# Performance work log

Hardware: AMD Instinct MI355X
Metric: run time of the kernel (lower is better)

## Reference

```python
"""One hybrid decoder layer (Hymba-style parallel head groups, DeepNorm post-LN).

Inputs: x (BATCH, SEQ, D_MODEL) float32 plus per-layer parameters stacked on a leading DEPTH axis.
Output: (BATCH, SEQ, D_MODEL).

Per layer:
  proj = x @ w_in + b_in   (single combined projection; columns partitioned among head groups)
  group A: LongNet-style dilated causal attention, mixture over (window, dilation) in
           {(128,1),(512,4),(2048,16)}; each pattern uses keys at distances 0, d, 2d, ..., window,
           gathered by stride; per-head outputs combined with weights = softmax denominators
  group B: causal sliding-window (128) grouped-query attention with learned per-head sinks
  both groups: rotary positions (theta 10000, full head dim) on q/k; per-group RMSNorm;
  concatenation over groups -> w_out
  x <- LayerNorm(alpha * x + mixer(x));  x <- LayerNorm(alpha * x + SwiGLU(x))
"""
import math
import jax, jax.numpy as jnp
from jax import lax
import numpy as np

D_MODEL = 2048
BATCH = 1
SEQ = 16384
DEPTH = 1

MIX_WIDTH = D_MODEL
A_HEAD_DIM = 128
A_WIDTH = MIX_WIDTH // 2
A_HEADS = A_WIDTH // A_HEAD_DIM
A_PATTERNS = ((128, 1), (512, 4), (2048, 16))
B_HEAD_DIM = 64
B_WIDTH = MIX_WIDTH - A_WIDTH
B_HEADS = B_WIDTH // B_HEAD_DIM
B_KV_HEADS = 2
B_GROUP = B_HEADS // B_KV_HEADS
B_KV_WIDTH = B_KV_HEADS * B_HEAD_DIM
B_WINDOW = 128
IN_WIDTH = 3 * A_WIDTH + B_WIDTH + 2 * B_KV_WIDTH
FF_MULTIPLE = 256
D_FF = ((8 * D_MODEL + 3 * FF_MULTIPLE - 1) // (3 * FF_MULTIPLE)) * FF_MULTIPLE
BLOCK = 128
ROPE_THETA = 10000.0
ALPHA = (2 * DEPTH) ** 0.25
BETA = (8 * DEPTH) ** -0.25
LN_EPS = 1e-5
RMS_EPS = 1e-6


def layer_norm(x, g, b):
    xf = x.astype(jnp.float32)
    mu = xf.mean(-1, keepdims=True)
    var = jnp.square(xf - mu).mean(-1, keepdims=True)
    return ((xf - mu) * lax.rsqrt(var + LN_EPS) * g + b).astype(x.dtype)


def rms_norm(x, g):
    xf = x.astype(jnp.float32)
    return xf * lax.rsqrt(jnp.square(xf).mean(-1, keepdims=True) + RMS_EPS) * g


def rope(x, pos):
    half = x.shape[-1] // 2
    inv_freq = ROPE_THETA ** (-jnp.arange(half, dtype=jnp.float32) / half)
    ang = pos.astype(jnp.float32)[:, None] * inv_freq[None, :]
    cos = jnp.cos(ang)[None, :, None, :]
    sin = jnp.sin(ang)[None, :, None, :]
    x1 = x[..., :half].astype(jnp.float32)
    x2 = x[..., half:].astype(jnp.float32)
    return jnp.concatenate([x1 * cos - x2 * sin, x2 * cos + x1 * sin], axis=-1).astype(x.dtype)


def banded_attention(q, k, v, max_dist):
    """Causal banded attention in blocks of BLOCK queries.
    q (N, L, KV, G, D); k, v (N, L, KV, D); L a multiple of BLOCK; max_dist <= BLOCK.
    Query at m attends keys at m - max_dist .. m. Returns (o, mx, l):
    o (N, L, KV, G, D) normalised by its own denominator, row max mx and denominator l (N, L, KV, G), f32."""
    N, L, KV, G, D = q.shape
    nb = L // BLOCK
    qb = (q * (1.0 / math.sqrt(D))).reshape(N, nb, BLOCK, KV, G, D)

    def with_prev(t):
        t = t.reshape(N, nb, BLOCK, KV, D)
        prev = jnp.pad(t, ((0, 0), (1, 0), (0, 0), (0, 0), (0, 0)))[:, :-1]
        return jnp.concatenate([prev, t], axis=2)

    kk = with_prev(k)
    vv = with_prev(v)
    s = jnp.einsum('nbqkgd,nbskd->nbkgqs', qb, kk, preferred_element_type=jnp.float32)
    qi = jnp.arange(BLOCK)[:, None]
    kj = jnp.arange(2 * BLOCK)[None, :]
    dist = qi + BLOCK - kj
    band = (dist >= 0) & (dist <= max_dist)
    key_pos = jnp.arange(nb)[:, None] * BLOCK + jnp.arange(2 * BLOCK)[None, :] - BLOCK
    valid = band[None, :, :] & (key_pos >= 0)[:, None, :]
    s = jnp.where(valid[None, :, None, None], s, -jnp.inf)
    mx = s.max(-1)
    p = jnp.exp(s - mx[..., None])
    l = p.sum(-1)
    o = jnp.einsum('nbkgqs,nbskd->nbqkgd', p, vv.astype(jnp.float32))
    mx = jnp.moveaxis(mx, -1, 2)
    l = jnp.moveaxis(l, -1, 2)
    o = o / l[..., None]
    return (o.reshape(N, L, KV, G, D), mx.reshape(N, L, KV, G), l.reshape(N, L, KV, G))


def dilated_mixture_attention(q, k, v):
    """LongNet mixture of dilations, causal. q, k, v (B, S, H, D) -> (B, S, H, D) f32.
    Pattern (w, d): keys at distances 0, d, ..., w from the query, gathered by stride d
    (position t = m*d + r lives in residue class r at index m), then a band of w/d+1 keys."""
    B, S, H, D = q.shape
    outs, maxes, dens = [], [], []
    for window, dil in A_PATTERNS:
        L = S // dil
        Lp = -(-L // BLOCK) * BLOCK

        def stride_gather(t):
            t = jnp.swapaxes(t.reshape(B, L, dil, H, D), 1, 2).reshape(B * dil, L, H, D)
            return jnp.pad(t, ((0, 0), (0, Lp - L), (0, 0), (0, 0)))

        def unstride(t):
            t = t[:, :L, :, 0]
            t = t.reshape((B, dil, L) + t.shape[2:])
            return jnp.swapaxes(t, 1, 2).reshape((B, S) + t.shape[3:])

        o, mx, l = banded_attention(stride_gather(q)[:, :, :, None], stride_gather(k),
                                    stride_gather(v), window // dil)
        outs.append(unstride(o))
        maxes.append(unstride(mx))
        dens.append(unstride(l))
    o = jnp.stack(outs)
    mx = jnp.stack(maxes)
    l = jnp.stack(dens)
    w = l * jnp.exp(mx - mx.max(0))
    return (w[..., None] * o).sum(0) / w.sum(0)[..., None]


def sink_window_attention(q, k, v, sinks):
    """Sliding-window GQA with per-head sinks. q (B,S,KV,G,D), k,v (B,S,KV,D), sinks (KV*G,)."""
    o, mx, l = banded_attention(q, k, v, B_WINDOW - 1)
    sink = sinks.astype(jnp.float32).reshape(B_KV_HEADS, B_GROUP)
    m_all = jnp.maximum(mx, sink)
    num = l * jnp.exp(mx - m_all)
    return o * (num / (num + jnp.exp(sink - m_all)))[..., None]


def token_mixer(x, w_in, b_in, sinks, g_mix_a, g_mix_b, w_out):
    B, S, _ = x.shape
    pos = jnp.arange(S)
    proj = jnp.einsum('bsd,de->bse', x, w_in) + b_in
    cuts = [A_WIDTH, 2 * A_WIDTH, 3 * A_WIDTH, 3 * A_WIDTH + B_WIDTH, 3 * A_WIDTH + B_WIDTH + B_KV_WIDTH]
    qa, ka, va, qb, kb, vb = jnp.split(proj, cuts, axis=-1)
    qa = rope(qa.reshape(B, S, A_HEADS, A_HEAD_DIM), pos)
    ka = rope(ka.reshape(B, S, A_HEADS, A_HEAD_DIM), pos)
    va = va.reshape(B, S, A_HEADS, A_HEAD_DIM)
    ya = dilated_mixture_attention(qa, ka, va).reshape(B, S, A_WIDTH)
    qb = rope(qb.reshape(B, S, B_HEADS, B_HEAD_DIM), pos).reshape(B, S, B_KV_HEADS, B_GROUP, B_HEAD_DIM)
    kb = rope(kb.reshape(B, S, B_KV_HEADS, B_HEAD_DIM), pos)
    vb = vb.reshape(B, S, B_KV_HEADS, B_HEAD_DIM)
    yb = sink_window_attention(qb, kb, vb, sinks).reshape(B, S, B_WIDTH)
    y = jnp.concatenate([rms_norm(ya, g_mix_a), rms_norm(yb, g_mix_b)], axis=-1).astype(x.dtype)
    return jnp.einsum('bse,ed->bsd', y, w_out)


def swiglu(x, w_up, w_down):
    gate, up = jnp.split(jnp.einsum('bsd,df->bsf', x, w_up), 2, axis=-1)
    return jnp.einsum('bsf,fd->bsd', jax.nn.silu(gate) * up, w_down)


def setup_inputs(seed: int = 0) -> dict:
    key = jax.random.key(seed)
    ks = jax.random.split(key, 14)
    f32 = jnp.float32
    x = jax.random.normal(ks[0], (BATCH, SEQ, D_MODEL), f32)
    col_scale = jnp.asarray(np.concatenate([
        np.ones(2 * A_WIDTH, np.float32), np.full(A_WIDTH, BETA, np.float32),
        np.ones(B_WIDTH + B_KV_WIDTH, np.float32), np.full(B_KV_WIDTH, BETA, np.float32)]))
    w_in = jax.random.normal(ks[1], (DEPTH, D_MODEL, IN_WIDTH), f32) * (D_MODEL ** -0.5) * col_scale
    b_in = 0.02 * jax.random.normal(ks[2], (DEPTH, IN_WIDTH), f32)
    sinks = 0.5 * jax.random.normal(ks[3], (DEPTH, B_HEADS), f32)
    g_mix_a = 1.0 + 0.02 * jax.random.normal(ks[4], (DEPTH, A_WIDTH), f32)
    g_mix_b = 1.0 + 0.02 * jax.random.normal(ks[5], (DEPTH, B_WIDTH), f32)
    w_out = jax.random.normal(ks[6], (DEPTH, MIX_WIDTH, D_MODEL), f32) * (MIX_WIDTH ** -0.5) * BETA
    ln1_g = 1.0 + 0.02 * jax.random.normal(ks[7], (DEPTH, D_MODEL), f32)
    ln1_b = 0.02 * jax.random.normal(ks[8], (DEPTH, D_MODEL), f32)
    w_up = jax.random.normal(ks[9], (DEPTH, D_MODEL, 2 * D_FF), f32) * (D_MODEL ** -0.5) * BETA
    w_down = jax.random.normal(ks[10], (DEPTH, D_FF, D_MODEL), f32) * (D_FF ** -0.5) * BETA
    ln2_g = 1.0 + 0.02 * jax.random.normal(ks[11], (DEPTH, D_MODEL), f32)
    ln2_b = 0.02 * jax.random.normal(ks[12], (DEPTH, D_MODEL), f32)
    return {"x": x, "w_in": w_in, "b_in": b_in, "sinks": sinks, "g_mix_a": g_mix_a,
            "g_mix_b": g_mix_b, "w_out": w_out, "ln1_g": ln1_g, "ln1_b": ln1_b,
            "w_up": w_up, "w_down": w_down, "ln2_g": ln2_g, "ln2_b": ln2_b}


def reference(x, w_in, b_in, sinks, g_mix_a, g_mix_b, w_out, ln1_g, ln1_b, w_up, w_down, ln2_g, ln2_b):
    for i in range(DEPTH):
        mix = token_mixer(x, w_in[i], b_in[i], sinks[i], g_mix_a[i], g_mix_b[i], w_out[i])
        x = layer_norm(ALPHA * x + mix, ln1_g[i], ln1_b[i])
        x = layer_norm(ALPHA * x + swiglu(x, w_up[i], w_down[i]), ln2_g[i], ln2_b[i])
    return x
```

## Files before the change

kernel.hip:

```cpp
#include <hip/hip_runtime.h>
#include <hip/hip_cooperative_groups.h>
#include <cstdio>
#include <cstdint>
#include <cmath>
namespace pg8 {
#define PG8_LAS __attribute__((address_space(3)))
typedef unsigned short bf16_t;
typedef short bf16x8 __attribute__((ext_vector_type(8)));
typedef float f32x4 __attribute__((ext_vector_type(4)));
typedef unsigned u32x4 __attribute__((ext_vector_type(4)));
constexpr int BM = 256, BK = 64, HALF = 128, HTB = HALF * BK * 2  , STAGE_BYTES = 8 * HTB, NXCD = 8, WGM = 8;

__host__ __device__ __forceinline__ int lds_byte(int r, int c) { const int st = (r >> 4) * 2 + (c >> 5), rr = r & 15, cc = c & 31, ob = rr * 64 + cc * 2; return st * 1024 + (ob ^ (((ob >> 9) & 1) << 5)); }
__host__ __device__ __forceinline__ void stage_rc(int b, int& R, int& C) { const int st = b / 1024, sb = b % 1024, swz = sb ^ (((sb >> 9) & 1) << 5); R = (st >> 1) * 16 + swz / 64; C = (st & 1) * 32 + (swz % 64) / 2; }
__host__ __device__ __forceinline__ int perm32(int rho) { const int n = rho >> 4, i = rho & 15; return 8 * (i >> 2) + 4 * n + (i & 3); }

struct Unit { int pm, pn; };
struct Gemm { const bf16_t* A; const bf16_t* Bt; int M, N, K; };

struct StaticOrder {
    int nM, nN, nwg, G, c;
    __host__ __device__ void init(int M, int N, int G_, int c_) { nM = M / BM; nN = N / BM; nwg = nM * nN; G = G_; c = c_; }
    __host__ __device__ bool next(int i, Unit& u) const {
        const long L = (long)i * G + c; if (L >= nwg) return false;
        int wgid = (int)L; { const int q = nwg / NXCD, r = nwg % NXCD, xcd = wgid % NXCD, off = wgid / NXCD; wgid = (xcd < r ? xcd * (q + 1) : r * (q + 1) + (xcd - r) * q) + off; }
        const int nig = WGM * nN, gid = wgid / nig, fm = gid * WGM, gsz = (nM - fm) < WGM ? (nM - fm) : WGM;
        u.pm = fm + ((wgid % nig) % gsz); u.pn = (wgid % nig) / gsz; return true;
    }
    __device__ __forceinline__ void a_ready(const Unit&) const {}
    __device__ __forceinline__ void done(const Unit&) const {}
};

__device__ __forceinline__ unsigned cvt_pk_bf16(float lo, float hi) { unsigned r; asm volatile("v_cvt_pk_bf16_f32 %0, %1, %2" : "=v"(r) : "v"(lo), "v"(hi)); return r; }
struct EpiProj {
    static constexpr bool PERM = true, AFTER_DRAIN = false, HAS_MID = false;
    bf16_t* O; int ldc; const float* bias; const float *cosA, *sinA, *cosB, *sinB;
    __device__ __forceinline__ void mid(f32x4 (&)[2][2][4][2], const Unit&, int, int) const {}
    __device__ __forceinline__ void operator()(const f32x4 (&acc)[2][2][4][2], const Unit& u, int wr, int wc, int fr, int fq) const {
        typedef unsigned u32x2 __attribute__((ext_vector_type(2)));
        const int row0 = u.pm * BM + wr * 64 + fr;
#pragma unroll
        for (int bj = 0; bj < 2; ++bj) {
            const int colt = u.pn * BM + bj * HALF; int l0, l1, tst = 0, toff = 0; const float *ct = nullptr, *st = nullptr;
            if (colt < 2048) { const int jj = 4 * wc + fq; l0 = colt + 4 * jj; l1 = l0 + 64; ct = cosA; st = sinA; tst = 64; toff = 4 * jj; }
            else if (colt >= 3072 && colt < 4224) { const int jj = 4 * (wc & 1) + fq; l0 = colt + (wc >> 1) * 64 + 4 * jj; l1 = l0 + 32; ct = cosB; st = sinB; tst = 32; toff = 4 * jj; }
            else { l0 = colt + wc * 32 + 8 * fq; l1 = l0 + 4; }
            const f32x4 b0 = *(const f32x4*)(bias + l0), b1 = *(const f32x4*)(bias + l1);
#pragma unroll
            for (int ai = 0; ai < 2; ++ai)
#pragma unroll
                for (int m = 0; m < 4; ++m) { const int row = row0 + ai * HALF + m * 16; const f32x4 v0 = acc[ai][bj][m][0] + b0, v1 = acc[ai][bj][m][1] + b1; f32x4 o0 = v0, o1 = v1;
                    if (ct) { const f32x4 cv = *(const f32x4*)(ct + (size_t)row * tst + toff), sv = *(const f32x4*)(st + (size_t)row * tst + toff); o0 = v0 * cv - v1 * sv; o1 = v1 * cv + v0 * sv; }
                    bf16_t* rowp = O + (size_t)row * ldc; u32x2 w0, w1; w0.x = cvt_pk_bf16(o0[0], o0[1]); w0.y = cvt_pk_bf16(o0[2], o0[3]); w1.x = cvt_pk_bf16(o1[0], o1[1]); w1.y = cvt_pk_bf16(o1[2], o1[3]);
                    *(u32x2*)(rowp + l0) = w0; *(u32x2*)(rowp + l1) = w1; }
        }
    }
};
struct EpiRes {
    static constexpr bool PERM = false, AFTER_DRAIN = false, HAS_MID = false;
    __device__ __forceinline__ void mid(f32x4 (&)[2][2][4][2], const Unit&, int, int) const {}
    const float* base; float* out; int ldc; float alpha;
    __device__ __forceinline__ void operator()(const f32x4 (&acc)[2][2][4][2], const Unit& u, int wr, int wc, int fr, int fq) const {
        const int col0 = u.pn * BM + wc * 32 + 4 * fq;
#pragma unroll
        for (int ai = 0; ai < 2; ++ai)
#pragma unroll
            for (int m = 0; m < 4; ++m) { const size_t off = (size_t)(u.pm * BM + ai * HALF + wr * 64 + m * 16 + fr) * ldc + col0;
#pragma unroll
                for (int bj = 0; bj < 2; ++bj)
#pragma unroll
                    for (int n = 0; n < 2; ++n) { const f32x4 bs = *(const f32x4*)(base + off + bj * HALF + n * 16);
                        *(f32x4*)(out + off + bj * HALF + n * 16) = bs * alpha + acc[ai][bj][m][n]; } }
    }
};
struct EpiResRms {
    static constexpr bool PERM = false, AFTER_DRAIN = false, HAS_MID = true;
    const float* base; float* out; int ldc; float alpha; const float* ssq; int mid_t; float inv_n, eps;
    __device__ __forceinline__ void mid(f32x4 (&acc)[2][2][4][2], const Unit& u, int wr, int fr) const {
#pragma unroll
        for (int ai = 0; ai < 2; ++ai)
#pragma unroll
            for (int m = 0; m < 4; ++m) { const int row = u.pm * BM + ai * HALF + wr * 64 + m * 16 + fr; const float sa = ssq[2 * row], sb = ssq[2 * row + 1];
                const float ratio = __builtin_amdgcn_sqrtf((sb * inv_n + eps) * __builtin_amdgcn_rcpf(sa * inv_n + eps));
                asm volatile("" ::: "memory");
#pragma unroll
                for (int bj = 0; bj < 2; ++bj)
#pragma unroll
                    for (int n = 0; n < 2; ++n) acc[ai][bj][m][n] = acc[ai][bj][m][n] * ratio; }
    }
    __device__ __forceinline__ void operator()(const f32x4 (&acc)[2][2][4][2], const Unit& u, int wr, int wc, int fr, int fq) const {
        const int col0 = u.pn * BM + wc * 32 + 4 * fq;
#pragma unroll
        for (int ai = 0; ai < 2; ++ai)
#pragma unroll
            for (int m = 0; m < 4; ++m) { const int row = u.pm * BM + ai * HALF + wr * 64 + m * 16 + fr; const size_t off = (size_t)row * ldc + col0;
                const float rb = __builtin_amdgcn_rsqf(ssq[2 * row + 1] * inv_n + eps);
#pragma unroll
                for (int bj = 0; bj < 2; ++bj)
#pragma unroll
                    for (int n = 0; n < 2; ++n) { const f32x4 bs = *(const f32x4*)(base + off + bj * HALF + n * 16);
                        *(f32x4*)(out + off + bj * HALF + n * 16) = bs * alpha + acc[ai][bj][m][n] * rb; } }
    }
};
struct EpiSwiglu {
    static constexpr bool PERM = true, AFTER_DRAIN = false, HAS_MID = false;
    __device__ __forceinline__ void mid(f32x4 (&)[2][2][4][2], const Unit&, int, int) const {}
    bf16_t* O; int ldc;
    __device__ __forceinline__ void operator()(const f32x4 (&acc)[2][2][4][2], const Unit& u, int wr, int wc, int fr, int fq) const {
        const int row0 = u.pm * BM + wr * 64 + fr; const int col0 = u.pn * HALF + wc * 32 + 8 * fq;
#pragma unroll
        for (int ai = 0; ai < 2; ++ai)
#pragma unroll
            for (int m = 0; m < 4; ++m) { bf16_t* rowp = O + (size_t)(row0 + ai * HALF + m * 16) * ldc + col0;
                float hv[8];
#pragma unroll
                for (int n = 0; n < 2; ++n)
#pragma unroll
                    for (int i = 0; i < 4; ++i) { const float gt = acc[ai][0][m][n][i], up = acc[ai][1][m][n][i];
                        const float sg = __builtin_amdgcn_rcpf(1.0f + __builtin_amdgcn_exp2f(-1.44269504089f * gt));
                        hv[n * 4 + i] = gt * sg * up; }
                u32x4 w; w.x = cvt_pk_bf16(hv[0], hv[1]); w.y = cvt_pk_bf16(hv[2], hv[3]); w.z = cvt_pk_bf16(hv[4], hv[5]); w.w = cvt_pk_bf16(hv[6], hv[7]);
                *(u32x4*)rowp = w; }
    }
};

template <class Epi, class Sched, bool ALIGN_EPI = false, bool SP2 = false>
__device__ __forceinline__ void gemm_phase(PG8_LAS unsigned char* lds, const Gemm g, const Sched& S, const Epi& E) {
    int tid_ = threadIdx.x; asm volatile("" : "+v"(tid_));
    const int tid = tid_, wid = __builtin_amdgcn_readfirstlane(tid >> 6), lane = tid & 63, wr = wid >> 2, wc = wid & 3, fr = lane & 15, fq = lane >> 4;
    const int K = g.K, nt = K / BK;
    unsigned voffA[2], voffB[2];
#pragma unroll
    for (int i = 0; i < 2; ++i) { int R, C; stage_rc(tid * 16 + i * 8192, R, C); const int Rb = Epi::PERM ? ((R & ~31) + perm32(R & 31)) : R;
        voffA[i] = (unsigned)(R * K + C) * 2u; voffB[i] = (unsigned)(Rb * K + C) * 2u; }
    const size_t kstep = (size_t)(BK * 2);
    const size_t hstep = (size_t)HALF * K * 2;
    const size_t tstep = 2 * hstep;
    const unsigned ldsw = (unsigned)wid * 1024u;
    const int aoff = lds_byte(wr * 64 + fr, fq * 8), boff = lds_byte(wc * 32 + fr, fq * 8);
#define PG8_SA(b, h) (((b) * 2 + (h)) * HTB)
#define PG8_SB(b, h) ((4 + (b) * 2 + (h)) * HTB)
#define PG8_STAGE(bufoff, gbase, voff) do { _Pragma("unroll") for (int _i = 0; _i < 2; ++_i) \
        __builtin_amdgcn_global_load_lds((const unsigned*)((const char*)(gbase) + (voff)[_i]), (PG8_LAS unsigned*)(lds + (bufoff) + ldsw + _i * 8192), 16, 0, 0); } while (0)
#define PG8_LDA(dst, b, h) do { _Pragma("unroll") for (int m = 0; m < 4; ++m) _Pragma("unroll") for (int k = 0; k < 2; ++k) dst[m][k] = *(const PG8_LAS bf16x8*)(lds + PG8_SA(b, h) + aoff + m * 2048 + k * 1024); } while (0)
#define PG8_LDB(dst, b, h) do { _Pragma("unroll") for (int n = 0; n < 2; ++n) _Pragma("unroll") for (int k = 0; k < 2; ++k) dst[n][k] = *(const PG8_LAS bf16x8*)(lds + PG8_SB(b, h) + boff + n * 2048 + k * 1024); } while (0)
#define PG8_MMA(ai, bj, At, Bt) do { __builtin_amdgcn_s_setprio(1); _Pragma("unroll") for (int m = 0; m < 4; ++m) _Pragma("unroll") for (int n = 0; n < 2; ++n) _Pragma("unroll") for (int k = 0; k < 2; ++k) \
        acc[ai][bj][m][n] = __builtin_amdgcn_mfma_f32_16x16x32_bf16(Bt[n][k], At[m][k], acc[ai][bj][m][n], 0, 0, 0); __builtin_amdgcn_s_setprio(0); } while (0)
#define PG8_WAIT_V(n) asm volatile("s_waitcnt vmcnt(" #n ")" ::: "memory")
#define PG8_WAIT_L(n) asm volatile("s_waitcnt lgkmcnt(" #n ")" ::: "memory")
#define PG8_BAR __builtin_amdgcn_s_barrier()
#define PG8_SCHED __builtin_amdgcn_sched_barrier(0)
    Unit cur, nxt; int ui = 0;
    if (!S.next(0, cur)) return;
    f32x4 acc[2][2][4][2];
#pragma unroll
    for (int a = 0; a < 2; ++a)
#pragma unroll
        for (int b = 0; b < 2; ++b)
#pragma unroll
            for (int m = 0; m < 4; ++m)
#pragma unroll
                for (int n = 0; n < 2; ++n) acc[a][b][m][n] = (f32x4){0.f, 0.f, 0.f, 0.f};
    bf16x8 At[4][2], B0[2][2], B1[2][2];
    const char* cA = (const char*)g.A + (size_t)cur.pm * tstep; const char* cB = (const char*)g.Bt + (size_t)cur.pn * tstep;
    S.a_ready(cur);
    if constexpr (SP2) {
        PG8_STAGE(PG8_SB(0, 0), cB, voffB); PG8_STAGE(PG8_SB(0, 1), cB + hstep, voffB); PG8_STAGE(PG8_SA(0, 0), cA, voffA); PG8_STAGE(PG8_SA(0, 1), cA + hstep, voffA);
        if (wr == 1) PG8_BAR;
        PG8_WAIT_V(2); PG8_BAR;
        PG8_STAGE(PG8_SB(1, 0), cB + kstep, voffB); PG8_STAGE(PG8_SA(1, 0), cA + kstep, voffA); PG8_STAGE(PG8_SB(1, 1), cB + hstep + kstep, voffB);
        PG8_WAIT_V(6); PG8_BAR;
    } else {
        PG8_STAGE(PG8_SB(0, 0), cB, voffB); PG8_STAGE(PG8_SA(0, 0), cA, voffA); PG8_STAGE(PG8_SB(0, 1), cB + hstep, voffB); PG8_STAGE(PG8_SA(0, 1), cA + hstep, voffA);
        if (wr == 1) PG8_BAR;
        PG8_WAIT_V(4); PG8_BAR;
        PG8_STAGE(PG8_SB(1, 0), cB + kstep, voffB); PG8_STAGE(PG8_SA(1, 0), cA + kstep, voffA); PG8_STAGE(PG8_SB(1, 1), cB + hstep + kstep, voffB);
        PG8_WAIT_V(6); PG8_BAR;
    }
    for (;;) {
        const bool has_next = S.next(ui + 1, nxt);
        const char* nA = has_next ? (const char*)g.A + (size_t)nxt.pm * tstep : cA; const char* nB = has_next ? (const char*)g.Bt + (size_t)nxt.pn * tstep : cB;
        for (int t = 0; t < nt; t += 2) {
            const bool last = (t == nt - 2);
            const char* a1 = cA + (size_t)(t + 1) * kstep;
            const char* a2 = last ? nA : cA + (size_t)(t + 2) * kstep; const char* b2 = last ? nB : cB + (size_t)(t + 2) * kstep;
            const char* a3 = a2 + kstep; const char* b3 = b2 + kstep;
            if (last && has_next) S.a_ready(nxt);
            if constexpr (Epi::HAS_MID) { if (t == E.mid_t) E.mid(acc, cur, wr, fr); }
            if constexpr (SP2) {
            PG8_LDB(B0, 0, 0); PG8_LDB(B1, 0, 1); PG8_SCHED; PG8_LDA(At, 0, 0); PG8_STAGE(PG8_SA(1, 1), a1 + hstep, voffA);
            PG8_WAIT_V(8); PG8_WAIT_L(0); PG8_BAR; PG8_MMA(0, 0, At, B0); PG8_MMA(0, 1, At, B1); PG8_BAR; PG8_SCHED;
            PG8_LDA(At, 0, 1); PG8_STAGE(PG8_SB(0, 0), b2, voffB); PG8_STAGE(PG8_SB(0, 1), b2 + hstep, voffB); PG8_STAGE(PG8_SA(0, 0), a2, voffA);
            PG8_WAIT_V(8); PG8_WAIT_L(0); PG8_BAR; PG8_MMA(1, 0, At, B0); PG8_MMA(1, 1, At, B1); PG8_BAR; PG8_SCHED;
            PG8_LDB(B0, 1, 0); PG8_LDB(B1, 1, 1); PG8_SCHED; PG8_LDA(At, 1, 0); PG8_STAGE(PG8_SA(0, 1), a2 + hstep, voffA);
            PG8_WAIT_V(8); PG8_WAIT_L(0); PG8_BAR; PG8_MMA(0, 0, At, B0); PG8_MMA(0, 1, At, B1); PG8_BAR; PG8_SCHED;
            PG8_LDA(At, 1, 1); PG8_STAGE(PG8_SB(1, 0), b3, voffB); PG8_STAGE(PG8_SB(1, 1), b3 + hstep, voffB); PG8_STAGE(PG8_SA(1, 0), a3, voffA);
            PG8_WAIT_V(8); PG8_WAIT_L(0); PG8_BAR; PG8_MMA(1, 0, At, B0); PG8_MMA(1, 1, At, B1); PG8_BAR; PG8_SCHED;
            } else {
            PG8_LDB(B0, 0, 0); PG8_SCHED; PG8_LDA(At, 0, 0); PG8_STAGE(PG8_SA(1, 1), a1 + hstep, voffA);
            PG8_WAIT_L(8); PG8_BAR; PG8_WAIT_L(0); PG8_MMA(0, 0, At, B0); PG8_BAR; PG8_SCHED;
            PG8_LDB(B1, 0, 1); PG8_STAGE(PG8_SB(0, 0), b2, voffB);
            PG8_BAR; PG8_WAIT_L(0); PG8_MMA(0, 1, At, B1); PG8_BAR;
            PG8_LDA(At, 0, 1); PG8_STAGE(PG8_SA(0, 0), a2, voffA);
            PG8_BAR; PG8_WAIT_L(0); PG8_MMA(1, 0, At, B0); PG8_BAR; PG8_SCHED;
            PG8_STAGE(PG8_SB(0, 1), b2 + hstep, voffB);
            PG8_WAIT_V(6); PG8_BAR; PG8_MMA(1, 1, At, B1); PG8_BAR;
            PG8_LDB(B0, 1, 0); PG8_SCHED; PG8_LDA(At, 1, 0); PG8_STAGE(PG8_SA(0, 1), a2 + hstep, voffA);
            PG8_WAIT_L(8); PG8_BAR; PG8_WAIT_L(0); PG8_MMA(0, 0, At, B0); PG8_BAR; PG8_SCHED;
            PG8_LDB(B1, 1, 1); PG8_STAGE(PG8_SB(1, 0), b3, voffB);
            PG8_BAR; PG8_WAIT_L(0); PG8_MMA(0, 1, At, B1); PG8_BAR;
            PG8_LDA(At, 1, 1); PG8_STAGE(PG8_SA(1, 0), a3, voffA);
            PG8_BAR; PG8_WAIT_L(0); PG8_MMA(1, 0, At, B0); PG8_BAR; PG8_SCHED;
            PG8_STAGE(PG8_SB(1, 1), b3 + hstep, voffB);
            PG8_WAIT_V(6); PG8_BAR; PG8_MMA(1, 1, At, B1); PG8_BAR;
            }
        }
        if constexpr (ALIGN_EPI) { if (wr == 0) PG8_BAR; }
        if constexpr (!Epi::AFTER_DRAIN) { E(acc, cur, wr, wc, fr, fq); S.done(cur); }
        if (!has_next) break;
#pragma unroll
        for (int a = 0; a < 2; ++a)
#pragma unroll
            for (int b = 0; b < 2; ++b)
#pragma unroll
                for (int m = 0; m < 4; ++m)
#pragma unroll
                    for (int n = 0; n < 2; ++n) acc[a][b][m][n] = (f32x4){0.f, 0.f, 0.f, 0.f};
        cur = nxt; cA = nA; cB = nB; ++ui;
        if constexpr (ALIGN_EPI) { if (wr == 1) PG8_BAR; }
    }
    PG8_WAIT_V(0);
    if constexpr (!ALIGN_EPI) { if (wr == 0) PG8_BAR; }
    PG8_BAR;
    if constexpr (Epi::AFTER_DRAIN) { E.fused(acc, cur, wr, wc, fr, fq, lds, wid, lane); S.done(cur); }
#undef PG8_SA
#undef PG8_SB
#undef PG8_STAGE
#undef PG8_LDA
#undef PG8_LDB
#undef PG8_MMA
#undef PG8_WAIT_V
#undef PG8_WAIT_L
#undef PG8_BAR
#undef PG8_SCHED
}
}

namespace cg = cooperative_groups;
#define GAS __attribute__((address_space(1)))
#define LAS __attribute__((address_space(3)))
typedef unsigned short bf16;
typedef unsigned v4u __attribute__((ext_vector_type(4)));
typedef unsigned v2u __attribute__((ext_vector_type(2)));
typedef float f32x4 __attribute__((ext_vector_type(4)));
typedef short bf16x8 __attribute__((ext_vector_type(8)));
typedef short s16x4 __attribute__((ext_vector_type(4)));

constexpr int NWAVES = 8, NTHREADS = NWAVES * 64;
constexpr int S = 16384, DM = 2048, INW = 4352, DFF = 5632, NUP = 2 * DFF;
constexpr int QA_OFF = 0, KA_OFF = 1024, VA_OFF = 2048, QB_OFF = 3072, KB_OFF = 4096, VB_OFF = 4224;
constexpr float ALPHA = 1.189207115002721f;
constexpr float LN_EPS = 1e-5f, RMS_EPS = 1e-6f;
constexpr int LDS_BYTES = 147456;

constexpr size_t MiB = 1u << 20;
constexpr size_t WS_SSQ = 0;
constexpr size_t WS_COSA = 1 * MiB, WS_SINA = 5 * MiB, WS_COSB = 9 * MiB, WS_SINB = 11 * MiB;
constexpr size_t WS_WI = 16 * MiB, WS_WO = 33 * MiB, WS_WU = 41 * MiB, WS_WD = 85 * MiB;
constexpr size_t WS_XB = 108 * MiB;
constexpr size_t WS_PROJ = 172 * MiB;
constexpr size_t WS_Y = 308 * MiB;
constexpr size_t WS_H = 172 * MiB;
constexpr size_t WS_END = 372 * MiB;
static_assert(WS_WI + (size_t)INW * DM * 2 <= WS_WO && WS_WO + (size_t)DM * DM * 2 <= WS_WU && WS_WU + (size_t)NUP * DM * 2 <= WS_WD && WS_WD + (size_t)DM * DFF * 2 <= WS_XB, "ws map (weights)");
static_assert(WS_XB + (size_t)S * DM * 2 <= WS_PROJ && WS_PROJ + (size_t)S * INW * 2 <= WS_Y && WS_Y + (size_t)S * DM * 2 <= WS_END && WS_H + (size_t)S * DFF * 2 <= WS_END, "ws map (activations)");

__device__ __forceinline__ unsigned f2bf(float f) { unsigned u = __builtin_bit_cast(unsigned, f); return (u + 0x7fffu + ((u >> 16) & 1u)) >> 16; }
__device__ __forceinline__ unsigned pk2(float lo, float hi) { return f2bf(lo) | (f2bf(hi) << 16); }
__device__ __forceinline__ float bflo(unsigned w) { return __builtin_bit_cast(float, w << 16); }
__device__ __forceinline__ float bfhi(unsigned w) { return __builtin_bit_cast(float, w & 0xffff0000u); }
#define LDS_WAIT() asm volatile("s_waitcnt lgkmcnt(0)" ::: "memory")

__device__ __forceinline__ float wave_sum(float v) {
#pragma unroll
    for (int o = 1; o < 64; o <<= 1) v += __shfl_xor(v, o);
    return v;
}

__device__ __forceinline__ void p0_transpose_item(const float* W, int K, int N, bf16* WT, int k0, int n0, int drow0, bool perm, const float* gk, LAS float* scr, int lane) {
#pragma unroll 8
    for (int i = 0; i < 32; ++i) { const int kk = 2 * i + (lane >> 5); float w = W[(size_t)(k0 + kk) * N + n0 + (lane & 31)]; if (gk) w *= gk[k0 + kk]; scr[kk * 33 + (lane & 31)] = w; }
    LDS_WAIT(); asm volatile("" ::: "memory");
    const int c = lane & 7;
#pragma unroll
    for (int j = 0; j < 4; ++j) { const int n = (lane >> 3) + 8 * j; const LAS float* s = scr + (8 * c) * 33 + n; const int dr = drow0 + (perm ? 8 * (n >> 2) + (n & 3) : n);
        v4u o; o.x = pk2(s[0 * 33], s[1 * 33]); o.y = pk2(s[2 * 33], s[3 * 33]); o.z = pk2(s[4 * 33], s[5 * 33]); o.w = pk2(s[6 * 33], s[7 * 33]);
        *(v4u*)(WT + (size_t)dr * K + k0 + 8 * c) = o; }
    LDS_WAIT(); asm volatile("" ::: "memory");
}

struct Args { const float* in[13]; float* out; unsigned char* ws; };

__device__ __forceinline__ void phase_prologue(const Args& a, LAS unsigned char* lds, int gw, int NGW, int lane, int wave) {
    unsigned char* ws = a.ws;
    LAS float* scr = (LAS float*)(lds + wave * 16384);
    const float* w_in = a.in[1]; const float* w_out = a.in[6]; const float* w_up = a.in[9]; const float* w_down = a.in[10];
    bf16* Wi = (bf16*)(ws + WS_WI); bf16* Wo = (bf16*)(ws + WS_WO); bf16* Wu = (bf16*)(ws + WS_WU); bf16* Wd = (bf16*)(ws + WS_WD);
    constexpr int I_IN = (DM / 64) * (INW / 32), I_OUT = (DM / 64) * (DM / 32), I_UP = (DM / 64) * (NUP / 32), I_DN = (DFF / 64) * (DM / 32);
    constexpr int NITEMS = I_IN + I_OUT + I_UP + I_DN;
    for (int it = gw; it < NITEMS; it += NGW) {
        int r = it;
        if (r < I_IN) { const int nb = INW / 32, kb = r / nb, n0 = (r % nb) * 32; int dr = n0; bool pm = false;
            if (n0 < 2048) { const int d0 = n0 & 127; dr = (n0 & ~127) + 2 * (d0 & 63) + 4 * (d0 >> 6); pm = true; }
            else if (n0 >= QB_OFF && n0 < VB_OFF) { const int d0 = n0 & 63; dr = (n0 & ~63) + 4 * (d0 >> 5); pm = true; }
            p0_transpose_item(w_in, DM, INW, Wi, kb * 64, n0, dr, pm, nullptr, scr, lane); continue; } r -= I_IN;
        if (r < I_OUT) { const int nb = DM / 32, kb = r / nb, n0 = (r % nb) * 32; p0_transpose_item(w_out, DM, DM, Wo, kb * 64, n0, n0, false, (kb * 64 < 1024) ? a.in[4] : a.in[5] - 1024, scr, lane); continue; } r -= I_OUT;
        if (r < I_UP) { const int nb = NUP / 32, kb = r / nb, n0 = (r % nb) * 32; const int half = n0 / DFF, rem = n0 % DFF;
            p0_transpose_item(w_up, DM, NUP, Wu, kb * 64, n0, 256 * (rem / 128) + 128 * half + (rem % 128), false, nullptr, scr, lane); continue; } r -= I_UP;
        { const int nb = DM / 32, kb = r / nb, n0 = (r % nb) * 32; p0_transpose_item(w_down, DFF, DM, Wd, kb * 64, n0, n0, false, nullptr, scr, lane); }
    }
    const int gt = gw * 64 + lane, NGT = NGW * 64;
    { const f32x4* x4 = (const f32x4*)a.in[0]; v4u* xb = (v4u*)(ws + WS_XB);
      for (int i = gt; i < S * DM / 8; i += NGT) { const f32x4 p = x4[2 * i], q = x4[2 * i + 1]; v4u o; o.x = pk2(p[0], p[1]); o.y = pk2(p[2], p[3]); o.z = pk2(q[0], q[1]); o.w = pk2(q[2], q[3]); xb[i] = o; } }
    { float* cA = (float*)(ws + WS_COSA); float* sA = (float*)(ws + WS_SINA); float* cB = (float*)(ws + WS_COSB); float* sB = (float*)(ws + WS_SINB);
      for (int i = gt; i < S * 96; i += NGT) { const int pos = i / 96, j = i % 96; const bool isA = j < 64; const int jj = isA ? j : j - 64;
          const double e = -(double)jj * (isA ? (13.287712379549449 / 64.0) : (13.287712379549449 / 32.0));
          const double inv = exp2(e); double turns = (double)pos * inv * 0.15915494309189535; turns -= floor(turns);
          const float fr = (float)turns; const float cv = __builtin_amdgcn_cosf(fr), sv = __builtin_amdgcn_sinf(fr);
          if (isA) { cA[pos * 64 + jj] = cv; sA[pos * 64 + jj] = sv; } else { cB[pos * 32 + jj] = cv; sB[pos * 32 + jj] = sv; } } }
    { float* ssq = (float*)(ws + WS_SSQ); for (int i = gt; i < S * 2; i += NGT) ssq[i] = 0.f; }
}

__device__ __forceinline__ void phase_rope(const Args& a, int gt, int NGT) {
    unsigned char* ws = a.ws; bf16* proj = (bf16*)(ws + WS_PROJ);
    const float* cA = (const float*)(ws + WS_COSA); const float* sA = (const float*)(ws + WS_SINA); const float* cB = (const float*)(ws + WS_COSB); const float* sB = (const float*)(ws + WS_SINB);
    for (int it = gt; it < S * 200; it += NGT) {
        const int pos = it / 200, i = it % 200; int col, pcol; const float *ct, *st;
        if (i < 128) { col = (i >> 3) * 128 + (i & 7) * 8; pcol = col + 64; ct = cA + pos * 64 + (i & 7) * 8; st = sA + pos * 64 + (i & 7) * 8; }
        else { const int j = i - 128; col = QB_OFF + (j >> 2) * 64 + (j & 3) * 8; pcol = col + 32; ct = cB + pos * 32 + (j & 3) * 8; st = sB + pos * 32 + (j & 3) * 8; }
        v4u* p1 = (v4u*)(proj + (size_t)pos * INW + col); v4u* p2 = (v4u*)(proj + (size_t)pos * INW + pcol);
        const v4u u1 = *p1, u2 = *p2; const f32x4 c0 = *(const f32x4*)ct, c1 = *(const f32x4*)(ct + 4), s0 = *(const f32x4*)st, s1 = *(const f32x4*)(st + 4);
        v4u o1, o2;
#pragma unroll
        for (int e = 0; e < 4; ++e) { const float xa = bflo(u1[e]), xb = bfhi(u1[e]), ya = bflo(u2[e]), yb = bfhi(u2[e]);
            const float ca = e < 2 ? c0[2 * e] : c1[2 * e - 4], cb = e < 2 ? c0[2 * e + 1] : c1[2 * e - 3], sa = e < 2 ? s0[2 * e] : s1[2 * e - 4], sb = e < 2 ? s0[2 * e + 1] : s1[2 * e - 3];
            o1[e] = pk2(xa * ca - ya * sa, xb * cb - yb * sb); o2[e] = pk2(ya * ca + xa * sa, yb * cb + xb * sb); }
        *p1 = o1; *p2 = o2;
    }
}

namespace att {
constexpr int VROW = 288, KROW = 272, VBUF = 32 * VROW, KBUF = 32 * KROW, WBUF = VBUF + KBUF;
__device__ __forceinline__ s16x4 vtr(const LAS unsigned char* p) { typedef short v4i16_t __attribute__((ext_vector_type(4)));
    return __builtin_bit_cast(s16x4, __builtin_amdgcn_ds_read_tr16_b64_v4i16((LAS v4i16_t*)p)); }
__device__ __forceinline__ unsigned cvtpk(float lo, float hi) { unsigned r; asm volatile("v_cvt_pk_bf16_f32 %0, %1, %2" : "=v"(r) : "v"(lo), "v"(hi)); return r; }

template <int D> struct KVS { bf16x8 k[D / 16]; bf16x8 v[D / 16]; };

template <int D>
__device__ __forceinline__ void load_kv(KVS<D>& t, const bf16* kcol, const bf16* vcol, int kbase, int dil, int b, int lane) {
    constexpr int CPR = D / 8;
#pragma unroll
    for (int i = 0; i < D / 16; ++i) { const int n = lane + 64 * i, row = n / CPR, ch = n % CPR; int kp = kbase + dil * (32 * b + row); kp = kp < 0 ? 0 : (kp > S - 1 ? S - 1 : kp);
        const size_t ro = (size_t)kp * INW + 8 * ch; t.k[i] = *(const bf16x8*)(kcol + ro); t.v[i] = *(const bf16x8*)(vcol + ro); }
}

template <int D>
__device__ __forceinline__ void span(f32x4 (&o)[D / 16], float& m, float& l, const bf16x8 (&qf)[D / 32], const bf16* kcol, const bf16* vcol,
                                     int kbase, int dil, int nblk, int tqrel, int maxdist, float sc, LAS unsigned char* kl, LAS unsigned char* vl, int lane) {
    const int c = lane & 15, g = lane >> 4, q4 = (lane & 15) >> 2, p4 = lane & 3;
    constexpr int CPR = D / 8;
    KVS<D> st;
    load_kv<D>(st, kcol, vcol, kbase, dil, 0, lane);
    for (int b = 0; b < nblk; ++b) {
#pragma unroll
        for (int i = 0; i < D / 16; ++i) { const int n = lane + 64 * i, row = n / CPR, ch = n % CPR; *(LAS bf16x8*)(kl + row * KROW + ch * 16) = st.k[i]; *(LAS bf16x8*)(vl + row * VROW + ch * 16) = st.v[i]; }
        if (b + 1 < nblk) load_kv<D>(st, kcol, vcol, kbase, dil, b + 1, lane);
        f32x4 a0 = {0.f, 0.f, 0.f, 0.f}, a1 = {0.f, 0.f, 0.f, 0.f};
#pragma unroll
        for (int ks = 0; ks < D / 32; ++ks) { const bf16x8 k0 = *(const LAS bf16x8*)(kl + c * KROW + 64 * ks + 16 * g), k1 = *(const LAS bf16x8*)(kl + (16 + c) * KROW + 64 * ks + 16 * g);
            a0 = __builtin_amdgcn_mfma_f32_16x16x32_bf16(k0, qf[ks], a0, 0, 0, 0); a1 = __builtin_amdgcn_mfma_f32_16x16x32_bf16(k1, qf[ks], a1, 0, 0, 0); }
        float s[8];
#pragma unroll
        for (int e = 0; e < 8; ++e) { const int jj = 32 * b + 16 * (e >> 2) + 4 * g + (e & 3); const int dist = tqrel - dil * jj; const bool ok = ((unsigned)dist <= (unsigned)maxdist) && (kbase + dil * jj >= 0);
            const float v = (e < 4 ? a0[e & 3] : a1[e & 3]) * sc; s[e] = ok ? v : -INFINITY; }
        float ml = fmaxf(fmaxf(fmaxf(s[0], s[1]), fmaxf(s[2], s[3])), fmaxf(fmaxf(s[4], s[5]), fmaxf(s[6], s[7])));
        ml = fmaxf(ml, __shfl_xor(ml, 16)); ml = fmaxf(ml, __shfl_xor(ml, 32));
        const float mn = fmaxf(m, ml); const float ms = (mn == -INFINITY) ? 0.f : mn;
        const float alpha = __builtin_amdgcn_exp2f(m - ms);
        float p[8], ps = 0.f;
#pragma unroll
        for (int e = 0; e < 8; ++e) { p[e] = __builtin_amdgcn_exp2f(s[e] - ms); ps += p[e]; }
        l = l * alpha + ps; m = mn;
#pragma unroll
        for (int nt = 0; nt < D / 16; ++nt) o[nt] = o[nt] * alpha;
        v4u pw; pw.x = cvtpk(p[0], p[1]); pw.y = cvtpk(p[2], p[3]); pw.z = cvtpk(p[4], p[5]); pw.w = cvtpk(p[6], p[7]);
        const bf16x8 pf = __builtin_bit_cast(bf16x8, pw);
#pragma unroll
        for (int nt = 0; nt < D / 16; ++nt) {
            const s16x4 r1 = vtr(vl + (4 * g + q4) * VROW + (16 * nt + 4 * p4) * 2), r2 = vtr(vl + (16 + 4 * g + q4) * VROW + (16 * nt + 4 * p4) * 2);
            bf16x8 vf; vf[0] = r1[0]; vf[1] = r1[1]; vf[2] = r1[2]; vf[3] = r1[3]; vf[4] = r2[0]; vf[5] = r2[1]; vf[6] = r2[2]; vf[7] = r2[3];
            o[nt] = __builtin_amdgcn_mfma_f32_16x16x32_bf16(vf, pf, o[nt], 0, 0, 0);
        }
    }
}

template <int D>
__device__ __forceinline__ void finish(const f32x4 (&o)[D / 16], float ltot, bf16* yrow  , float* ssqp, int lane) {
    const float inv = 1.0f / ltot; float sq = 0.f;
#pragma unroll
    for (int nt = 0; nt < D / 16; ++nt) { const f32x4 v = o[nt] * inv; sq += (v[0] * v[0] + v[1] * v[1]) + (v[2] * v[2] + v[3] * v[3]);
        v2u w; w.x = cvtpk(v[0], v[1]); w.y = cvtpk(v[2], v[3]); *(v2u*)(yrow + 16 * nt) = w; }
    sq += __shfl_xor(sq, 16); sq += __shfl_xor(sq, 32);
    if ((lane >> 4) == 0) atomicAdd(ssqp, sq);
}
}

__device__ __forceinline__ void phase_attention(const Args& a, LAS unsigned char* lds, int gw, int NGW, int lane, int wave) {
    unsigned char* ws = a.ws; const bf16* proj = (const bf16*)(ws + WS_PROJ); bf16* Y = (bf16*)(ws + WS_Y); float* ssq = (float*)(ws + WS_SSQ);
    const float* sinks = a.in[3];
    LAS unsigned char* vl = lds + wave * att::WBUF; LAS unsigned char* kl = vl + att::VBUF;
    const int c = lane & 15, g = lane >> 4;
    const int G_ = NGW / NWAVES; const bool xa = (G_ % 8) == 0; const int wpx = xa ? (G_ / 8) * NWAVES : NGW;
    const int ti0 = xa ? ((int)(blockIdx.x >> 3) * NWAVES + wave) : gw; const int nti = xa ? 1024 : 8 * 1024;
    for (int ti = ti0; ti < nti; ti += wpx) {
        const int t = xa ? (((int)blockIdx.x & 7) << 10) + ti : ti;
        const int r = t & 15, mb = (t >> 4) & 63, h = t >> 10; const int t0 = r + 256 * mb, tq = t0 + 16 * c;
        bf16x8 qf[4];
#pragma unroll
        for (int ks = 0; ks < 4; ++ks) qf[ks] = *(const bf16x8*)(proj + (size_t)tq * INW + QA_OFF + h * 128 + 32 * ks + 8 * g);
        f32x4 o[8];
#pragma unroll
        for (int nt = 0; nt < 8; ++nt) o[nt] = (f32x4){0.f, 0.f, 0.f, 0.f};
        float m = -INFINITY, l = 0.f;
        const bf16* kcol = proj + KA_OFF + h * 128; const bf16* vcol = proj + VA_OFF + h * 128;
        const float sc = 1.44269504089f * 0.08838834764831845f;
        att::span<128>(o, m, l, qf, kcol, vcol, t0 - 128, 1, 12, 16 * c + 128, 128, sc, kl, vl, lane);
        att::span<128>(o, m, l, qf, kcol, vcol, t0 - 512, 4, 6, 16 * c + 512, 512, sc, kl, vl, lane);
        att::span<128>(o, m, l, qf, kcol, vcol, t0 - 2048, 16, 5, 16 * c + 2048, 2048, sc, kl, vl, lane);
        float lt = l; lt += __shfl_xor(lt, 16); lt += __shfl_xor(lt, 32);
        att::finish<128>(o, lt, Y + (size_t)tq * DM + h * 128 + 4 * g, ssq + 2 * tq, lane);
    }
    for (int t = gw; t < 16 * 1024; t += NGW) {
        const int hl = t & 7, pb = (t >> 3) & 1023, kvh = t >> 13, hq = kvh * 8 + hl; const int tq = 16 * pb + c;
        bf16x8 qf[2];
#pragma unroll
        for (int ks = 0; ks < 2; ++ks) qf[ks] = *(const bf16x8*)(proj + (size_t)tq * INW + QB_OFF + hq * 64 + 32 * ks + 8 * g);
        f32x4 o[4];
#pragma unroll
        for (int nt = 0; nt < 4; ++nt) o[nt] = (f32x4){0.f, 0.f, 0.f, 0.f};
        float m = -INFINITY, l = 0.f;
        const bf16* kcol = proj + KB_OFF + kvh * 64; const bf16* vcol = proj + VB_OFF + kvh * 64;
        att::span<64>(o, m, l, qf, kcol, vcol, 16 * pb - 128, 1, 5, c + 128, 127, 1.44269504089f * 0.125f, kl, vl, lane);
        float lt = l; lt += __shfl_xor(lt, 16); lt += __shfl_xor(lt, 32);
        lt += __builtin_amdgcn_exp2f(sinks[hq] * 1.44269504089f - m);
        att::finish<64>(o, lt, Y + (size_t)tq * DM + 1024 + hq * 64 + 4 * g, ssq + 2 * tq + 1, lane);
    }
}

__device__ __forceinline__ void phase_rms(const Args& a, int gt, int NGT) {
    unsigned char* ws = a.ws; v4u* Y = (v4u*)(ws + WS_Y); const float* ssq = (const float*)(ws + WS_SSQ);
    const float* ga = a.in[4]; const float* gb = a.in[5];
    for (int i = gt; i < S * DM / 8; i += NGT) { const int pos = i >> 8, c8 = (i & 255) * 8; const int grp = c8 >> 10;
        const float rs = 1.0f / sqrtf(ssq[2 * pos + grp] * (1.0f / 1024.0f) + RMS_EPS);
        const float* gp = grp ? gb + (c8 - 1024) : ga + c8; const f32x4 g0 = *(const f32x4*)gp, g1 = *(const f32x4*)(gp + 4);
        const v4u u = Y[i]; v4u o;
        o.x = pk2(bflo(u.x) * rs * g0[0], bfhi(u.x) * rs * g0[1]); o.y = pk2(bflo(u.y) * rs * g0[2], bfhi(u.y) * rs * g0[3]);
        o.z = pk2(bflo(u.z) * rs * g1[0], bfhi(u.z) * rs * g1[1]); o.w = pk2(bflo(u.w) * rs * g1[2], bfhi(u.w) * rs * g1[3]);
        Y[i] = o; }
}

__device__ __forceinline__ void phase_ln(float* buf, const float* gam, const float* bet, bf16* xb, int gw, int NGW, int lane) {
    for (int row = gw; row < S; row += NGW) {
        f32x4* xr = (f32x4*)(buf + (size_t)row * DM) + lane;
        f32x4 v[8]; float s = 0.f;
#pragma unroll
        for (int j = 0; j < 8; ++j) { v[j] = xr[64 * j]; s += (v[j][0] + v[j][1]) + (v[j][2] + v[j][3]); }
        const float mean = wave_sum(s) * (1.f / DM); float s2 = 0.f;
#pragma unroll
        for (int j = 0; j < 8; ++j) { v[j] = v[j] - mean; s2 += (v[j][0] * v[j][0] + v[j][1] * v[j][1]) + (v[j][2] * v[j][2] + v[j][3] * v[j][3]); }
        const float rstd = 1.f / sqrtf(wave_sum(s2) * (1.f / DM) + LN_EPS);
#pragma unroll
        for (int j = 0; j < 8; ++j) { const f32x4 gg = *((const f32x4*)gam + lane + 64 * j), bb = *((const f32x4*)bet + lane + 64 * j);
            const f32x4 ov = v[j] * rstd * gg + bb; xr[64 * j] = ov;
            if (xb) { v2u w; w.x = pk2(ov[0], ov[1]); w.y = pk2(ov[2], ov[3]); *((v2u*)(xb + (size_t)row * DM) + lane + 64 * j) = w; } }
    }
}

__global__ void __launch_bounds__(NTHREADS, 2) hymba_fwd(Args args) {
    extern __shared__ __attribute__((aligned(16))) unsigned char lds_raw[];
    LAS unsigned char* lds = (LAS unsigned char*)lds_raw;
    cg::grid_group grid = cg::this_grid();
    const int tid = threadIdx.x, lane = tid & 63, wave = __builtin_amdgcn_readfirstlane(tid >> 6);
    const int G = gridDim.x, gw = blockIdx.x * NWAVES + wave, NGW = G * NWAVES, gt = blockIdx.x * NTHREADS + tid, NGT = G * NTHREADS;
    unsigned char* ws = args.ws;
    bf16* Wi = (bf16*)(ws + WS_WI); bf16* Wo = (bf16*)(ws + WS_WO); bf16* Wu = (bf16*)(ws + WS_WU); bf16* Wd = (bf16*)(ws + WS_WD);
    bf16* XB = (bf16*)(ws + WS_XB); bf16* PROJ = (bf16*)(ws + WS_PROJ); bf16* Y = (bf16*)(ws + WS_Y); bf16* H = (bf16*)(ws + WS_H);

    phase_prologue(args, lds, gw, NGW, lane, wave);
    grid.sync();
    {
        pg8::Gemm g{XB, Wi, S, INW, DM}; pg8::StaticOrder So; So.init(S, INW, G, (int)blockIdx.x);
        pg8::EpiProj E{PROJ, INW, args.in[2], (const float*)(ws + WS_COSA), (const float*)(ws + WS_SINA), (const float*)(ws + WS_COSB), (const float*)(ws + WS_SINB)};
        pg8::gemm_phase<pg8::EpiProj, pg8::StaticOrder, true, true>(lds, g, So, E);
    }
    grid.sync();
    phase_attention(args, lds, gw, NGW, lane, wave);
    grid.sync();
    {
        pg8::Gemm g{Y, Wo, S, DM, DM}; pg8::StaticOrder So; So.init(S, DM, G, (int)blockIdx.x);
        pg8::EpiResRms E{args.in[0], args.out, DM, ALPHA, (const float*)(ws + WS_SSQ), 16, 1.0f / 1024.0f, RMS_EPS};
        pg8::gemm_phase<pg8::EpiResRms, pg8::StaticOrder, true, true>(lds, g, So, E);
    }
    grid.sync();
    phase_ln(args.out, args.in[7], args.in[8], XB, gw, NGW, lane);
    grid.sync();
    {
        pg8::Gemm g{XB, Wu, S, NUP, DM}; pg8::StaticOrder So; So.init(S, NUP, G, (int)blockIdx.x);
        pg8::EpiSwiglu E{H, DFF};
        pg8::gemm_phase<pg8::EpiSwiglu, pg8::StaticOrder, true, true>(lds, g, So, E);
    }
    grid.sync();
    {
        pg8::Gemm g{H, Wd, S, DM, DFF}; pg8::StaticOrder So; So.init(S, DM, G, (int)blockIdx.x);
        pg8::EpiRes E{args.out, args.out, DM, ALPHA};
        pg8::gemm_phase<pg8::EpiRes, pg8::StaticOrder, true, true>(lds, g, So, E);
    }
    grid.sync();
    phase_ln(args.out, args.in[11], args.in[12], nullptr, gw, NGW, lane);
}

extern "C" void kernel_launch(void* const* d_in, const int* in_sizes, int n_in, void* d_out, int out_size, void* d_ws, size_t ws_size, hipStream_t stream) {
    static int grid = 0;
    if (grid == 0) {
        if (n_in != 13 || in_sizes[0] != S * DM || out_size != S * DM || ws_size < WS_END) { fprintf(stderr, "kernel_launch: unexpected shapes (n_in %d, in0 %d, out %d, ws %zu)\n", n_in, n_in > 0 ? in_sizes[0] : -1, out_size, ws_size); grid = -1; return; }
        int dev = 0, cus = 0, per_cu = 0;
        if (hipGetDevice(&dev) != hipSuccess || hipDeviceGetAttribute(&cus, hipDeviceAttributeMultiprocessorCount, dev) != hipSuccess) { grid = -1; return; }
        if (hipFuncSetAttribute((const void*)hymba_fwd, hipFuncAttributeMaxDynamicSharedMemorySize, LDS_BYTES) != hipSuccess) { fprintf(stderr, "kernel_launch: hipFuncSetAttribute failed\n"); grid = -1; return; }
        if (hipOccupancyMaxActiveBlocksPerMultiprocessor(&per_cu, (const void*)hymba_fwd, NTHREADS, LDS_BYTES) != hipSuccess || per_cu < 1) { fprintf(stderr, "kernel_launch: occupancy query gave %d\n", per_cu); per_cu = 1; }
        (void)hipGetLastError();
        grid = cus * per_cu;
    }
    if (grid < 0) return;
    Args a{};
    for (int i = 0; i < 13; ++i) a.in[i] = (const float*)d_in[i];
    a.out = (float*)d_out; a.ws = (unsigned char*)d_ws;
    void* kargs[] = {&a};
    hipError_t e = hipLaunchCooperativeKernel((const void*)hymba_fwd, dim3(grid), dim3(NTHREADS), kargs, LDS_BYTES, stream);
    if (e != hipSuccess) fprintf(stderr, "cooperative launch failed: %s (grid %d)\n", hipGetErrorString(e), grid);
}
```

Measured before the change: 1.969 ms.

## Replace grid-wide syncs with hierarchical per-XCD atomic barrier

Swaps the cooperative-groups grid.sync calls between phases for a custom two-level barrier. Blocks first synchronise on a per-XCD counter, and one leader per XCD then meets the others on a top-level counter. Spinning uses relaxed agent-scope atomics with s_sleep and a timeout flag. The aim is to reduce barrier latency and contention on a single global counter, at the risk of subtle memory-ordering bugs and a timeout path that silently breaks synchronisation.

New measurement: 1.814 ms. 1.09x faster.

```diff
diff --git a/kernel.hip b/kernel.hip
--- a/kernel.hip
+++ b/kernel.hip
@@ -265,6 +265,7 @@
 
 constexpr size_t MiB = 1u << 20;
 constexpr size_t WS_SSQ = 0;
+constexpr size_t WS_BAR = 512 * 1024;
 constexpr size_t WS_COSA = 1 * MiB, WS_SINA = 5 * MiB, WS_COSB = 9 * MiB, WS_SINB = 11 * MiB;
 constexpr size_t WS_WI = 16 * MiB, WS_WO = 33 * MiB, WS_WU = 41 * MiB, WS_WD = 85 * MiB;
 constexpr size_t WS_XB = 108 * MiB;
@@ -297,6 +298,75 @@
         v4u o; o.x = pk2(s[0 * 33], s[1 * 33]); o.y = pk2(s[2 * 33], s[3 * 33]); o.z = pk2(s[4 * 33], s[5 * 33]); o.w = pk2(s[6 * 33], s[7 * 33]);
         *(v4u*)(WT + (size_t)dr * K + k0 + 8 * c) = o; }
     LDS_WAIT(); asm volatile("" ::: "memory");
+}
+
+#define RLX_AGENT __ATOMIC_RELAXED, __HIP_MEMORY_SCOPE_AGENT
+#define XB_TMO      128
+#define XB_XCNT(j)  (256  + 64 * (j))
+#define XB_XSUB(j)  (1280 + 64 * (j))
+#define XB_XGEN(j)  (2304 + 64 * (j))
+#define XB_TOP      3328
+#define XB_TOPGEN   3392
+#define XCD_BAR_WORDS 3456
+#define XB_SPIN_CAP (1u << 18)
+
+__device__ __forceinline__ unsigned xb_ld(unsigned* p)              { return __hip_atomic_load(p, __ATOMIC_RELAXED, __HIP_MEMORY_SCOPE_AGENT); }
+__device__ __forceinline__ unsigned xb_add(unsigned* p, unsigned v) { return __hip_atomic_fetch_add(p, v, __ATOMIC_RELAXED, __HIP_MEMORY_SCOPE_AGENT); }
+__device__ __forceinline__ unsigned xb_xcc_id() { return (unsigned)__builtin_amdgcn_s_getreg((3 << 11) | 20) & 0xFu; }
+#define XB_SPIN(cond, bar) do { unsigned _sp = 0; while (cond) { __builtin_amdgcn_s_sleep(1); \
+    if ((++_sp & 255u) == 0u) { if (xb_ld(&(bar)[XB_TMO])) break; if (_sp > XB_SPIN_CAP) { atomicAdd(&(bar)[XB_TMO], 1u); break; } } } } while (0)
+
+struct XcdBarrier {
+    unsigned* bar; unsigned x;
+    volatile LAS unsigned* st;
+};
+
+__device__ __forceinline__ XcdBarrier xcd_barrier_post(unsigned* bar, volatile LAS unsigned* st) {
+    XcdBarrier b; b.bar = bar; b.x = xb_xcc_id(); b.st = st;
+    if (threadIdx.x == 0) (void)xb_add(&bar[XB_XCNT(b.x)], 1u);
+    return b;
+}
+__device__ __forceinline__ void xcd_barrier_complete(unsigned* bar, unsigned x, unsigned& nloc, unsigned& nx) {
+    const unsigned G = gridDim.x * gridDim.y * gridDim.z;
+    unsigned sum, cnt, mine, sp = 0u;
+    for (;;) {
+        sum = 0u; cnt = 0u; mine = 0u;
+#pragma unroll
+        for (unsigned j = 0; j < 16; ++j) { const unsigned c = xb_ld(&bar[XB_XCNT(j)]); sum += c; cnt += (c > 0u) ? 1u : 0u; mine = (j == x) ? c : mine; }
+        if (sum == G) break;
+        __builtin_amdgcn_s_sleep(1);
+        if ((++sp & 255u) == 0u) { if (xb_ld(&bar[XB_TMO])) break; if (sp > XB_SPIN_CAP) { atomicAdd(&bar[XB_TMO], 1u); break; } }
+    }
+    nloc = mine > 0u ? mine : 1u; nx = cnt > 0u ? cnt : 1u;
+}
+
+__device__ __forceinline__ void xcd_barrier(const XcdBarrier& b) {
+    asm volatile("s_waitcnt vmcnt(0)" ::: "memory");
+    __syncthreads();
+    if (threadIdx.x == 0) {
+        unsigned* bar = b.bar;
+        __builtin_amdgcn_s_waitcnt(0);
+        unsigned nloc = b.st[0], nx = b.st[1];
+        if (nloc == 0u) { xcd_barrier_complete(bar, b.x, nloc, nx); b.st[0] = nloc; b.st[1] = nx; }
+        const unsigned old = xb_add(&bar[XB_XSUB(b.x)], 1u);
+        const unsigned gen = old / nloc;
+        if (old + 1u == (gen + 1u) * nloc) {
+            __builtin_amdgcn_fence(__ATOMIC_RELEASE, "agent");
+            asm volatile("s_waitcnt vmcnt(0)" ::: "memory");
+            const unsigned og = xb_add(&bar[XB_TOP], 1u);
+            const unsigned tg = og / nx;
+            if (og + 1u == (tg + 1u) * nx) xb_add(&bar[XB_TOPGEN], 1u);
+            else XB_SPIN(xb_ld(&bar[XB_TOPGEN]) == tg, bar);
+            __builtin_amdgcn_fence(__ATOMIC_ACQUIRE, "agent");
+            xb_add(&bar[XB_XGEN(b.x)], 1u);
+            asm volatile("s_waitcnt vmcnt(0)" ::: "memory");
+        } else {
+            XB_SPIN(xb_ld(&bar[XB_XGEN(b.x)]) == gen, bar);
+            __builtin_amdgcn_fence(__ATOMIC_ACQUIRE, "agent");
+            asm volatile("s_waitcnt vmcnt(0)" ::: "memory");
+        }
+    }
+    __syncthreads();
 }
 
 struct Args { const float* in[13]; float* out; unsigned char* ws; };
@@ -497,36 +567,42 @@
     bf16* Wi = (bf16*)(ws + WS_WI); bf16* Wo = (bf16*)(ws + WS_WO); bf16* Wu = (bf16*)(ws + WS_WU); bf16* Wd = (bf16*)(ws + WS_WD);
     bf16* XB = (bf16*)(ws + WS_XB); bf16* PROJ = (bf16*)(ws + WS_PROJ); bf16* Y = (bf16*)(ws + WS_Y); bf16* H = (bf16*)(ws + WS_H);
 
+    unsigned* barw = (unsigned*)(ws + WS_BAR);
+    if (blockIdx.x == 0) for (int i = tid; i < XCD_BAR_WORDS; i += NTHREADS) __hip_atomic_store(barw + i, 0u, RLX_AGENT);
+    volatile LAS unsigned* bst = (volatile LAS unsigned*)(lds + LDS_BYTES - 16);
+    if (tid < 4) bst[tid] = 0u;
     phase_prologue(args, lds, gw, NGW, lane, wave);
     grid.sync();
+    const XcdBarrier xbar = xcd_barrier_post(barw, bst);
+#define SEAM() xcd_barrier(xbar)
     {
         pg8::Gemm g{XB, Wi, S, INW, DM}; pg8::StaticOrder So; So.init(S, INW, G, (int)blockIdx.x);
         pg8::EpiProj E{PROJ, INW, args.in[2], (const float*)(ws + WS_COSA), (const float*)(ws + WS_SINA), (const float*)(ws + WS_COSB), (const float*)(ws + WS_SINB)};
         pg8::gemm_phase<pg8::EpiProj, pg8::StaticOrder, true, true>(lds, g, So, E);
     }
-    grid.sync();
+    SEAM();
     phase_attention(args, lds, gw, NGW, lane, wave);
-    grid.sync();
+    SEAM();
     {
         pg8::Gemm g{Y, Wo, S, DM, DM}; pg8::StaticOrder So; So.init(S, DM, G, (int)blockIdx.x);
         pg8::EpiResRms E{args.in[0], args.out, DM, ALPHA, (const float*)(ws + WS_SSQ), 16, 1.0f / 1024.0f, RMS_EPS};
         pg8::gemm_phase<pg8::EpiResRms, pg8::StaticOrder, true, true>(lds, g, So, E);
     }
-    grid.sync();
+    SEAM();
     phase_ln(args.out, args.in[7], args.in[8], XB, gw, NGW, lane);
-    grid.sync();
+    SEAM();
     {
         pg8::Gemm g{XB, Wu, S, NUP, DM}; pg8::StaticOrder So; So.init(S, NUP, G, (int)blockIdx.x);
         pg8::EpiSwiglu E{H, DFF};
         pg8::gemm_phase<pg8::EpiSwiglu, pg8::StaticOrder, true, true>(lds, g, So, E);
     }
-    grid.sync();
+    SEAM();
     {
         pg8::Gemm g{H, Wd, S, DM, DFF}; pg8::StaticOrder So; So.init(S, DM, G, (int)blockIdx.x);
         pg8::EpiRes E{args.out, args.out, DM, ALPHA};
         pg8::gemm_phase<pg8::EpiRes, pg8::StaticOrder, true, true>(lds, g, So, E);
     }
-    grid.sync();
+    SEAM();
     phase_ln(args.out, args.in[11], args.in[12], nullptr, gw, NGW, lane);
 }
 
```
